# Kernel optimization log

Measured on AMD Instinct MI355X. Metric: run time of the kernel, lower is better.

Reference implementation:

```python
"""Hybrid autoregressive decoder trunk: DEPTH post-norm (DeepNorm) layers. Each layer runs a token mixer made of
parallel head groups (stick-breaking attention | multi-head latent attention | multi-scale retention) that all
read the same normalised stream through one combined input projection. The group outputs are concatenated and
passed through one output projection. A squared-ReLU MLP follows. 16 learned meta tokens are prepended before
layer 0 and dropped from the output.

Inputs:  x (BATCH, SEQ, D_MODEL) float32, meta_tokens (N_META, D_MODEL), per-layer stacked weights.
Output:  (BATCH, SEQ, D_MODEL) float32.
"""
import jax, jax.numpy as jnp
from jax import lax
import numpy as np

D_MODEL = 1024
BATCH = 8
SEQ = 4096
DEPTH = 4

N_META = 16
BLOCK = 128
N_PAD = (-N_META) % BLOCK

SB_HEADS = 8
SB_HEAD_DIM = 64
MLA_HEADS = 8
MLA_NOPE = 64
MLA_ROPE = 32
MLA_V = 64
MLA_Q_LORA = 384
MLA_KV_LORA = 256
RET_HEADS = 4
RET_QK = 64
RET_V = 128

D_SB = SB_HEADS * SB_HEAD_DIM
D_MLA = MLA_HEADS * MLA_V
D_RET = RET_HEADS * RET_V
D_MIX = D_SB + D_MLA + D_RET
D_FF = 4 * D_MODEL

IN_SIZES = (D_SB, D_SB, D_SB,
            MLA_Q_LORA, MLA_KV_LORA, MLA_ROPE,
            RET_HEADS * RET_QK, RET_HEADS * RET_QK, D_RET, D_RET)
IN_SPLITS = tuple(int(s) for s in np.cumsum(IN_SIZES)[:-1])
N_IN = int(sum(IN_SIZES))

ROPE_THETA = 10000.0
LN_EPS = 1e-5
DN_ALPHA = (2 * DEPTH) ** 0.25
DN_BETA = (8 * DEPTH) ** -0.25
RET_GAMMA = tuple(1.0 - 2.0 ** (-5 - h) for h in range(RET_HEADS))


def layer_norm(x, g, b):
    x32 = x.astype(jnp.float32)
    mu = jnp.mean(x32, -1, keepdims=True)
    var = jnp.mean(jnp.square(x32 - mu), -1, keepdims=True)
    y = (x32 - mu) * lax.rsqrt(var + LN_EPS)
    return (y * g.astype(jnp.float32) + b.astype(jnp.float32)).astype(x.dtype)


def rms_norm(x, g):
    x32 = x.astype(jnp.float32)
    y = x32 * lax.rsqrt(jnp.mean(jnp.square(x32), -1, keepdims=True) + LN_EPS)
    return (y * g.astype(jnp.float32)).astype(x.dtype)


def head_norm(y):
    y32 = y.astype(jnp.float32)
    mu = jnp.mean(y32, -1, keepdims=True)
    var = jnp.mean(jnp.square(y32 - mu), -1, keepdims=True)
    return (y32 - mu) * lax.rsqrt(var + LN_EPS)


def apply_rope(x, pos):
    half = x.shape[-1] // 2
    inv = ROPE_THETA ** (-jnp.arange(half, dtype=jnp.float32) / half)
    ang = pos[:, None] * inv[None, :]
    cos = jnp.cos(ang)[:, None, :]
    sin = jnp.sin(ang)[:, None, :]
    x1, x2 = x[..., :half], x[..., half:]
    return jnp.concatenate([x1 * cos - x2 * sin, x1 * sin + x2 * cos], -1).astype(x.dtype)


def stick_breaking_attention(q, k, v, valid):
    L, d = q.shape[1], q.shape[-1]
    scale = d ** -0.5
    outs = []
    for i in range(L // BLOCK):
        q0, q1 = i * BLOCK, (i + 1) * BLOCK
        z = jnp.einsum("bqhd,bkhd->bhqk", q[:, q0:q1], k[:, :q1]).astype(jnp.float32) * scale
        t_idx = jnp.arange(q0, q1)[:, None]
        s_idx = jnp.arange(q1)[None, :]
        mask = (s_idx < t_idx) & valid[None, :q1]
        log_beta = jnp.where(mask, jax.nn.log_sigmoid(z), -jnp.inf)
        log_keep = jnp.where(mask, jax.nn.log_sigmoid(-z), 0.0)
        incl = lax.cumsum(log_keep, axis=3, reverse=True)
        excl = jnp.concatenate([incl[..., 1:], jnp.zeros_like(incl[..., :1])], axis=-1)
        w = jnp.exp(log_beta + excl)
        outs.append(jnp.einsum("bhqk,bkhd->bqhd", w.astype(v.dtype), v[:, :q1]))
    return jnp.concatenate(outs, axis=1)


def mla_attention(q_nope, q_rope, k_nope, k_rope, v, valid):
    L = q_nope.shape[1]
    scale = (MLA_NOPE + MLA_ROPE) ** -0.5
    outs = []
    for i in range(L // BLOCK):
        q0, q1 = i * BLOCK, (i + 1) * BLOCK
        s = (jnp.einsum("bqhd,bkhd->bhqk", q_nope[:, q0:q1], k_nope[:, :q1])
             + jnp.einsum("bqhd,bkd->bhqk", q_rope[:, q0:q1], k_rope[:, :q1])).astype(jnp.float32) * scale
        t_idx = jnp.arange(q0, q1)[:, None]
        s_idx = jnp.arange(q1)[None, :]
        mask = (s_idx <= t_idx) & (valid[None, :q1] | (s_idx == t_idx))
        p = jax.nn.softmax(jnp.where(mask, s, -jnp.inf), axis=-1)
        outs.append(jnp.einsum("bhqk,bkhd->bqhd", p.astype(v.dtype), v[:, :q1]))
    return jnp.concatenate(outs, axis=1)


def multiscale_retention(q, k, v):
    B, L, H, dk = q.shape
    dv = v.shape[-1]
    n = L // BLOCK
    log_g = jnp.log(jnp.array(RET_GAMMA, jnp.float32))
    idx = jnp.arange(BLOCK, dtype=jnp.float32)
    diff = idx[:, None] - idx[None, :]
    d_in = jnp.where(diff[None] >= 0, jnp.exp(jnp.maximum(diff, 0.0)[None] * log_g[:, None, None]), 0.0)
    q_decay = jnp.exp((idx[:, None] + 1.0) * log_g[None, :])
    k_decay = jnp.exp((BLOCK - 1.0 - idx[:, None]) * log_g[None, :])
    c_decay = jnp.exp(BLOCK * log_g)

    def to_chunks(a):
        return jnp.moveaxis(a.astype(jnp.float32).reshape(B, n, BLOCK, H, a.shape[-1]), 1, 0)

    def step(state, inp):
        qc, kc, vc = inp
        inner = jnp.einsum("bqhd,bkhd->bhqk", qc, kc) * d_in[None]
        y = (jnp.einsum("bhqk,bkhe->bqhe", inner, vc)
             + jnp.einsum("bqhd,bhde->bqhe", qc, state) * q_decay[None, :, :, None])
        state = (state * c_decay[None, :, None, None]
                 + jnp.einsum("bkhd,bkhe->bhde", kc * k_decay[None, :, :, None], vc))
        return state, y

    state0 = jnp.zeros((B, H, dk, dv), jnp.float32)
    _, ys = lax.scan(step, state0, (to_chunks(q), to_chunks(k), to_chunks(v)))
    return jnp.moveaxis(ys, 0, 1).reshape(B, L, H, dv)


def hybrid_mixer(h, w_in, q_norm_g, kv_norm_g, w_uq, w_ukv, w_out, pos, valid):
    B, L, _ = h.shape
    proj = h @ w_in
    sb_q, sb_k, sb_v, c_q, c_kv, k_r, r_q, r_k, r_v, r_g = jnp.split(proj, IN_SPLITS, axis=-1)

    hs = lambda a, nh: a.reshape(B, L, nh, -1)
    out_a = stick_breaking_attention(hs(sb_q, SB_HEADS), hs(sb_k, SB_HEADS), hs(sb_v, SB_HEADS), valid)

    q = (rms_norm(c_q, q_norm_g) @ w_uq).reshape(B, L, MLA_HEADS, MLA_NOPE + MLA_ROPE)
    q_nope, q_rope = q[..., :MLA_NOPE], apply_rope(q[..., MLA_NOPE:], pos)
    kv = (rms_norm(c_kv, kv_norm_g) @ w_ukv).reshape(B, L, MLA_HEADS, MLA_NOPE + MLA_V)
    k_nope, v_b = kv[..., :MLA_NOPE], kv[..., MLA_NOPE:]
    k_rope = apply_rope(k_r[:, :, None, :], pos)[:, :, 0]
    out_b = mla_attention(q_nope, q_rope, k_nope, k_rope, v_b, valid)

    rq = apply_rope(hs(r_q, RET_HEADS), pos)
    rk = apply_rope(hs(r_k, RET_HEADS), pos) * (RET_QK ** -0.5)
    rk = jnp.where(valid[None, :, None, None], rk, jnp.zeros_like(rk))
    y_c = head_norm(multiscale_retention(rq, rk, hs(r_v, RET_HEADS))).reshape(B, L, D_RET)
    out_c = (jax.nn.silu(r_g.astype(jnp.float32)) * y_c).astype(h.dtype)

    mixed = jnp.concatenate([out_a.reshape(B, L, D_SB), out_b.reshape(B, L, D_MLA), out_c], axis=-1)
    return mixed @ w_out


def squared_relu_mlp(h, w1, w2):
    return jnp.square(jax.nn.relu(h @ w1)) @ w2


def setup_inputs(seed: int = 0) -> dict:
    key = jax.random.key(seed)
    ks = jax.random.split(key, 16)
    f32 = jnp.float32

    def nrm(k, shape, std):
        return jax.random.normal(k, shape, f32) * std

    return {
        "x": nrm(ks[0], (BATCH, SEQ, D_MODEL), 1.0),
        "meta_tokens": nrm(ks[1], (N_META, D_MODEL), 1.0),
        "ln_emb_g": 1.0 + nrm(ks[2], (D_MODEL,), 0.02),
        "ln_emb_b": nrm(ks[3], (D_MODEL,), 0.02),
        "w_in": nrm(ks[4], (DEPTH, D_MODEL, N_IN), D_MODEL ** -0.5),
        "mla_q_norm": 1.0 + nrm(ks[5], (DEPTH, MLA_Q_LORA), 0.02),
        "mla_kv_norm": 1.0 + nrm(ks[6], (DEPTH, MLA_KV_LORA), 0.02),
        "w_uq": nrm(ks[7], (DEPTH, MLA_Q_LORA, MLA_HEADS * (MLA_NOPE + MLA_ROPE)), MLA_Q_LORA ** -0.5),
        "w_ukv": nrm(ks[8], (DEPTH, MLA_KV_LORA, MLA_HEADS * (MLA_NOPE + MLA_V)), MLA_KV_LORA ** -0.5),
        "w_out": nrm(ks[9], (DEPTH, D_MIX, D_MODEL), DN_BETA * D_MIX ** -0.5),
        "ln1_g": 1.0 + nrm(ks[10], (DEPTH, D_MODEL), 0.02),
        "ln1_b": nrm(ks[11], (DEPTH, D_MODEL), 0.02),
        "w_ff1": nrm(ks[12], (DEPTH, D_MODEL, D_FF), D_MODEL ** -0.5),
        "w_ff2": nrm(ks[13], (DEPTH, D_FF, D_MODEL), DN_BETA * D_FF ** -0.5),
        "ln2_g": 1.0 + nrm(ks[14], (DEPTH, D_MODEL), 0.02),
        "ln2_b": nrm(ks[15], (DEPTH, D_MODEL), 0.02),
    }


def reference(x, meta_tokens, ln_emb_g, ln_emb_b, w_in, mla_q_norm, mla_kv_norm, w_uq, w_ukv, w_out,
              ln1_g, ln1_b, w_ff1, w_ff2, ln2_g, ln2_b):
    B, S, _ = x.shape
    meta = jnp.broadcast_to(meta_tokens[None].astype(x.dtype), (B, N_META, D_MODEL))
    pad = jnp.zeros((B, N_PAD, D_MODEL), x.dtype)
    h = jnp.concatenate([pad, meta, x], axis=1)
    L = h.shape[1]
    pos_i = jnp.arange(L) - N_PAD
    valid = pos_i >= 0
    pos = pos_i.astype(jnp.float32)
    h = layer_norm(h, ln_emb_g, ln_emb_b)
    for l in range(DEPTH):
        mix = hybrid_mixer(h, w_in[l], mla_q_norm[l], mla_kv_norm[l], w_uq[l], w_ukv[l], w_out[l], pos, valid)
        h = layer_norm(DN_ALPHA * h + mix, ln1_g[l], ln1_b[l])
        h = layer_norm(DN_ALPHA * h + squared_relu_mlp(h, w_ff1[l], w_ff2[l]), ln2_g[l], ln2_b[l])
    return h[:, N_PAD + N_META:]
```

## Files before the change

### kernel.hip

```cpp
#include <hip/hip_runtime.h>
#include <hip/hip_cooperative_groups.h>
#include <cstdio>
#include <cstdint>
namespace cg = cooperative_groups;
#ifndef MK_SPLIT
#define MK_SPLIT 0
#endif
namespace pg8 {
#define PG8_LAS __attribute__((address_space(3)))
typedef unsigned short bf16_t;
typedef short bf16x8 __attribute__((ext_vector_type(8)));
typedef float f32x4 __attribute__((ext_vector_type(4)));
typedef unsigned u32x4 __attribute__((ext_vector_type(4)));
constexpr int BM = 256, BK = 64, HALF = 128, HTB = HALF * BK * 2  , STAGE_BYTES = 8 * HTB, NXCD = 8, WGM = 8;

__host__ __device__ __forceinline__ int lds_byte(int r, int c) { const int st = (r >> 4) * 2 + (c >> 5), rr = r & 15, cc = c & 31, ob = rr * 64 + cc * 2; return st * 1024 + (ob ^ (((ob >> 9) & 1) << 5)); }
__host__ __device__ __forceinline__ void stage_rc(int b, int& R, int& C) { const int st = b / 1024, sb = b % 1024, swz = sb ^ (((sb >> 9) & 1) << 5); R = (st >> 1) * 16 + swz / 64; C = (st & 1) * 32 + (swz % 64) / 2; }
__host__ __device__ __forceinline__ int perm32(int rho) { const int n = rho >> 4, i = rho & 15; return 8 * (i >> 2) + 4 * n + (i & 3); }

struct Unit { int pm, pn, kt0; };
struct Gemm { const bf16_t* A; const bf16_t* Bt; int M, N, K, ld; };

struct StaticOrder {
    int nM, nN, nwg, G, c;
    __host__ __device__ void init(int M, int N, int G_, int c_) { nM = M / BM; nN = N / BM; nwg = nM * nN; G = G_; c = c_; }
    __host__ __device__ bool next(int i, Unit& u) const {
        const long L = (long)i * G + c; if (L >= nwg) return false;
        int wgid = (int)L; { const int q = nwg / NXCD, r = nwg % NXCD, xcd = wgid % NXCD, off = wgid / NXCD; wgid = (xcd < r ? xcd * (q + 1) : r * (q + 1) + (xcd - r) * q) + off; }
        const int nig = WGM * nN, gid = wgid / nig, fm = gid * WGM, gsz = (nM - fm) < WGM ? (nM - fm) : WGM;
        u.pm = fm + ((wgid % nig) % gsz); u.pn = (wgid % nig) / gsz; u.kt0 = 0; return true;
    }
    __device__ __forceinline__ void a_ready(const Unit&) const {}
    __device__ __forceinline__ void done(const Unit&) const {}
};
template <class Epi, class Sched, bool ALIGN_EPI = false, bool SP2 = false>
__device__ __forceinline__ void gemm_phase(PG8_LAS unsigned char* lds, const Gemm g, const Sched& S, const Epi& E) {
    int tid_l = threadIdx.x; asm volatile("" : "+v"(tid_l));
// ... 108 lines not shown
#undef PG8_LDA
#undef PG8_LDB
#undef PG8_MMA
#undef PG8_WAIT_V
#undef PG8_WAIT_L
#undef PG8_BAR
#undef PG8_SCHED
}
}

constexpr int BATCH = 8, SEQ = 4096, DM = 1024, DEPTH = 4, NPAD = 112, LSEQ = 4224, MROWS = BATCH * LSEQ;
constexpr int NIN_LOG = 3744, NIN = 3840, DFF = 4096, DMIX = 1536;
constexpr float LN_EPS = 1e-5f, DN_ALPHA = 1.681792830507429f;
constexpr int NWAVES = 8, NTHREADS = 512;
constexpr int LDS_BYTES = 147456;
constexpr int NPHASES = 1 + 8 * DEPTH;

typedef unsigned short bf16;
typedef float f32x4 __attribute__((ext_vector_type(4)));
typedef float f32x2 __attribute__((ext_vector_type(2)));
typedef float f32x16 __attribute__((ext_vector_type(16)));
typedef short bf16x8 __attribute__((ext_vector_type(8)));
typedef unsigned u32x2 __attribute__((ext_vector_type(2)));
typedef unsigned u32x4 __attribute__((ext_vector_type(4)));
typedef __bf16 bf16x2_t __attribute__((ext_vector_type(2)));
#define LAS __attribute__((address_space(3)))

constexpr size_t MiB = 1u << 20;
constexpr size_t WS_H = 0, WS_HB = 132 * MiB, WS_W = 198 * MiB, WS_MISC = 226 * MiB, WS_B = 230 * MiB, WS_PART = 494 * MiB, WS_END = 510 * MiB;
constexpr size_t W_IN = 0, W_UQ = W_IN + (size_t)NIN * 1024 * 2, W_UKV = W_UQ + (size_t)768 * 384 * 2, W_OUT = W_UKV + (size_t)1024 * 256 * 2,
                 W_FF1 = W_OUT + (size_t)1024 * 1536 * 2, W_FF2 = W_FF1 + (size_t)4096 * 1024 * 2, W_TOTAL = W_FF2 + (size_t)1024 * 4096 * 2;
static_assert(W_TOTAL <= 28 * MiB, "weights region");
constexpr size_t MISC_CTL = 0, CTL_BYTES = 65536, MISC_TAB64 = 65536, MISC_TAB32 = MISC_TAB64 + (size_t)LSEQ * 32 * 8, MISC_SSQ = MISC_TAB32 + (size_t)LSEQ * 16 * 8,
                 MISC_END = MISC_SSQ + (size_t)DEPTH * 2 * MROWS * 4;
static_assert(MISC_END <= 4 * MiB, "misc region");
constexpr size_t B_MIX = 0, B_KSB = 99 * MiB, B_VTSB = 132 * MiB, B_RQ = 165 * MiB, B_RK = B_RQ + 33 * MiB / 2, B_RVT = 198 * MiB, B_KN = 231 * MiB, B_U = 0;
constexpr size_t O_VTMLA = 0, O_CQ = 33 * MiB, O_CKV = O_CQ + (size_t)MROWS * 384 * 2, O_QR = O_CKV + (size_t)MROWS * 256 * 2, O_KR = O_QR + (size_t)MROWS * 256 * 2, O_END = O_KR + (size_t)MROWS * 32 * 2;
constexpr size_t O_DT = 93 * MiB, O_RKT = 109 * MiB;
static_assert(O_END <= O_DT && O_RKT + (size_t)MROWS * 256 * 2 <= 128 * MiB, "d_out scratch");

__device__ __forceinline__ unsigned f2bf(float f) { unsigned u = __builtin_bit_cast(unsigned, f); return (u + 0x7fffu + ((u >> 16) & 1u)) >> 16; }
__device__ __forceinline__ unsigned cvtpk(float lo, float hi) { f32x2 v = {lo, hi}; bf16x2_t b = __builtin_convertvector(v, bf16x2_t); return __builtin_bit_cast(unsigned, b); }
__device__ __forceinline__ float bf2f(unsigned short b) { return __builtin_bit_cast(float, (unsigned)b << 16); }
__device__ __forceinline__ float ex2(float x) { return __builtin_amdgcn_exp2f(x); }
__device__ __forceinline__ float wave_sum(float v) {
#pragma unroll
    for (int o = 1; o < 64; o <<= 1) v += __shfl_xor(v, o);
    return v;
}
__device__ __forceinline__ float ret_lg(int h) {
    return h == 0 ? -0.04580368961312479f : h == 1 ? -0.02272007650008353f : h == 2 ? -0.011315313227834146f : -0.005646563141142063f;
}

struct Ptrs {
    const float* in[16]; float* out; unsigned char* ws;
    float* H; bf16* HB; bf16* Win; bf16* Wuq; bf16* Wukv; bf16* Wout; bf16* W1; bf16* W2;
    unsigned* ctl; f32x2* tab64; f32x2* tab32; float* ssq;
    bf16 *MIX, *KSB, *VTSB, *RQ, *RK, *RVT, *KN, *U, *VTMLA, *CQ, *CKV, *QR, *KR, *RKT; float* DT;
};

#define GAS __attribute__((address_space(1)))
__device__ __forceinline__ void fill_ptrs(Ptrs& P, unsigned char* wsl_, float* outl_) {
    unsigned char* wsl = (unsigned char*)(GAS unsigned char*)wsl_; float* outl = (float*)(GAS float*)outl_;
    P.out = outl; P.ws = wsl;
    P.H = (float*)(wsl + WS_H); P.HB = (bf16*)(wsl + WS_HB);
    unsigned char* wb = wsl + WS_W;
    P.Win = (bf16*)(wb + W_IN); P.Wuq = (bf16*)(wb + W_UQ); P.Wukv = (bf16*)(wb + W_UKV); P.Wout = (bf16*)(wb + W_OUT); P.W1 = (bf16*)(wb + W_FF1); P.W2 = (bf16*)(wb + W_FF2);
    unsigned char* mb = wsl + WS_MISC;
    P.ctl = (unsigned*)(mb + MISC_CTL); P.tab64 = (f32x2*)(mb + MISC_TAB64); P.tab32 = (f32x2*)(mb + MISC_TAB32); P.ssq = (float*)(mb + MISC_SSQ);
    unsigned char* bb = wsl + WS_B;
    P.MIX = (bf16*)(bb + B_MIX); P.KSB = (bf16*)(bb + B_KSB); P.VTSB = (bf16*)(bb + B_VTSB); P.RQ = (bf16*)(bb + B_RQ); P.RK = (bf16*)(bb + B_RK); P.RVT = (bf16*)(bb + B_RVT);
    P.KN = (bf16*)(bb + B_KN); P.U = (bf16*)(bb + B_U);
    unsigned char* ob = (unsigned char*)outl;
    P.VTMLA = (bf16*)(ob + O_VTMLA); P.CQ = (bf16*)(ob + O_CQ); P.CKV = (bf16*)(ob + O_CKV); P.QR = (bf16*)(ob + O_QR); P.KR = (bf16*)(ob + O_KR); P.RKT = (bf16*)(ob + O_RKT); P.DT = (float*)(ob + O_DT);
}
#define EPI_PTRS Ptrs P; { size_t z_ = 0; asm volatile("" : "+s"(z_)); fill_ptrs(P, ws_ + z_, out_ + z_); } \
                 float* ssq_q = P.ssq + (size_t)(2 * layer_) * MROWS; float* ssq_kv = ssq_q + MROWS; (void)ssq_q; (void)ssq_kv;
using pg8::Unit;
#define EPI_ROWS_BEGIN  _Pragma("unroll") for (int ai = 0; ai < 2; ++ai) _Pragma("unroll") for (int m = 0; m < 4; ++m) { const int row = u.pm * 256 + ai * 128 + wr * 64 + m * 16 + fr; const int cl = wc * 32 + fq * 4; (void)cl;
#define EPI_ROWS_END    asm volatile("" ::: "memory"); }
#define EPI_COLS_BEGIN  _Pragma("unroll") for (int bj = 0; bj < 2; ++bj) _Pragma("unroll") for (int n = 0; n < 2; ++n) { const int co = bj * 128 + n * 16; const int c = co + cl; (void)c; const f32x4 v = acc[ai][bj][m][n];
#define EPI_COLS_END    }

__device__ __forceinline__ void st_bf4(bf16* p, f32x4 v) { u32x2 w; w.x = cvtpk(v[0], v[1]); w.y = cvtpk(v[2], v[3]); *(u32x2*)p = w; }

struct EpiIn {
    static constexpr bool PERM = false, AFTER_DRAIN = false;
    unsigned char* ws_; float* out_; int layer_;
    __device__ __forceinline__ void plain(const f32x4 (&acc)[2][2][4][2], const Unit& u, int wr, int wc, int fr, int fq, bf16* dst, int ld, int col0) const {
        EPI_ROWS_BEGIN
            bf16* rp = dst + (unsigned)(row * ld + col0 + cl);
            EPI_COLS_BEGIN st_bf4(rp + co, v); EPI_COLS_END
        EPI_ROWS_END
    }
    template <int HD> __device__ __forceinline__ void transposed(const f32x4 (&acc)[2][2][4][2], const Unit& u, int wr, int wc, int fr, int fq, bf16* dst, int cc0) const {
        constexpr int NH = 512 / HD;
        EPI_ROWS_BEGIN
            const int b = row / LSEQ, t = row - b * LSEQ;
            EPI_COLS_BEGIN
                const int cc = cc0 + c, head = cc / HD, d = cc % HD;
                bf16* q = dst + ((size_t)(b * NH + head) * HD + d) * LSEQ + t;
                q[0] = (bf16)f2bf(v[0]); q[LSEQ] = (bf16)f2bf(v[1]); q[2 * LSEQ] = (bf16)f2bf(v[2]); q[3 * LSEQ] = (bf16)f2bf(v[3]);
            EPI_COLS_END
        EPI_ROWS_END
    }
    __device__ __forceinline__ void withssq(const f32x4 (&acc)[2][2][4][2], const Unit& u, int wr, int wc, int fr, int fq, bf16* dst, int ld, int col0, float* ssq, int nbj) const {
        EPI_ROWS_BEGIN
            float s = 0.f; bf16* rp = dst + (unsigned)(row * ld + col0 + cl);
#pragma unroll
            for (int bj = 0; bj < 2; ++bj) if (bj < nbj) {
#pragma unroll
                for (int n = 0; n < 2; ++n) { const f32x4 v = acc[ai][bj][m][n];
                    st_bf4(rp + bj * 128 + n * 16, v); s += (v[0] * v[0] + v[1] * v[1]) + (v[2] * v[2] + v[3] * v[3]); } }
            s += __shfl_xor(s, 16); s += __shfl_xor(s, 32);
            if (fq == 0) atomicAdd(ssq + row, s);
        EPI_ROWS_END
    }
    template <bool ISK> __device__ __forceinline__ void rope64(const Ptrs& P, const f32x4 (&acc)[2][2][4][2], const Unit& u, int wr, int wc, int fr, int fq, bf16* dst) const {
        EPI_ROWS_BEGIN
            const int b = row / LSEQ, t = row - b * LSEQ; const int d0 = 16 * (wc & 1) + 4 * fq;
            const f32x4* tp = (const f32x4*)(P.tab64 + (size_t)t * 32 + d0); const f32x4 cs0 = tp[0], cs1 = tp[1];
#pragma unroll
            for (int bj = 0; bj < 2; ++bj) { const int hd = 2 * bj + (wc >> 1); const f32x4 x1 = acc[ai][bj][m][0], x2 = acc[ai][bj][m][1];
                float f;
                if (ISK) f = (t >= NPAD) ? ex2(-(float)(t & 63) * ret_lg(hd)) : 0.f; else f = ex2((float)(t & 31) * ret_lg(hd));
                f32x4 o1, o2;
                o1[0] = (x1[0] * cs0[0] - x2[0] * cs0[1]) * f; o2[0] = (x1[0] * cs0[1] + x2[0] * cs0[0]) * f;
                o1[1] = (x1[1] * cs0[2] - x2[1] * cs0[3]) * f; o2[1] = (x1[1] * cs0[3] + x2[1] * cs0[2]) * f;
                o1[2] = (x1[2] * cs1[0] - x2[2] * cs1[1]) * f; o2[2] = (x1[2] * cs1[1] + x2[2] * cs1[0]) * f;
                o1[3] = (x1[3] * cs1[2] - x2[3] * cs1[3]) * f; o2[3] = (x1[3] * cs1[3] + x2[3] * cs1[2]) * f;
                bf16* q = dst + (size_t)row * 256 + 64 * hd + d0; st_bf4(q, o1); st_bf4(q + 32, o2);
                if (ISK) { bf16* qt = P.RKT + ((size_t)(b * 4 + hd) * 64 + d0) * LSEQ + t;
#pragma unroll
                    for (int j = 0; j < 4; ++j) { qt[(size_t)j * LSEQ] = (bf16)f2bf(o1[j]); qt[(size_t)(32 + j) * LSEQ] = (bf16)f2bf(o2[j]); } } }
        EPI_ROWS_END
    }
    __device__ __forceinline__ void operator()(const f32x4 (&acc)[2][2][4][2], const Unit& u, int wr, int wc, int fr, int fq) const {
        const int pn = u.pn; EPI_PTRS
        if (pn < 2) plain(acc, u, wr, wc, fr, fq, P.MIX, DMIX, pn * 256);
        else if (pn < 4) plain(acc, u, wr, wc, fr, fq, P.KSB, 512, (pn - 2) * 256);
        else if (pn < 6) transposed<64>(acc, u, wr, wc, fr, fq, P.VTSB, (pn - 4) * 256);
        else if (pn == 6) rope64<false>(P, acc, u, wr, wc, fr, fq, P.RQ);
        else if (pn == 7) rope64<true>(P, acc, u, wr, wc, fr, fq, P.RK);
        else if (pn < 10) transposed<128>(acc, u, wr, wc, fr, fq, P.RVT, (pn - 8) * 256);
        else if (pn < 12) plain(acc, u, wr, wc, fr, fq, P.MIX, DMIX, 1024 + (pn - 10) * 256);
        else if (pn == 12) withssq(acc, u, wr, wc, fr, fq, P.CKV, 256, 0, ssq_kv, 2);
        else if (pn == 13) withssq(acc, u, wr, wc, fr, fq, P.CQ, 384, 0, ssq_q, 2);
        else {
            withssq(acc, u, wr, wc, fr, fq, P.CQ, 384, 256, ssq_q, 1);
            if (wc == 0) {
                EPI_ROWS_BEGIN
                    const int b = row / LSEQ, t = row - b * LSEQ;
                    const f32x4* tp = (const f32x4*)(P.tab32 + (size_t)t * 16 + 4 * fq); const f32x4 cs0 = tp[0], cs1 = tp[1];
                    const f32x4 x1 = acc[ai][1][m][0], x2 = acc[ai][1][m][1]; f32x4 o1, o2;
                    o1[0] = x1[0] * cs0[0] - x2[0] * cs0[1]; o2[0] = x1[0] * cs0[1] + x2[0] * cs0[0];
                    o1[1] = x1[1] * cs0[2] - x2[1] * cs0[3]; o2[1] = x1[1] * cs0[3] + x2[1] * cs0[2];
                    o1[2] = x1[2] * cs1[0] - x2[2] * cs1[1]; o2[2] = x1[2] * cs1[1] + x2[2] * cs1[0];
                    o1[3] = x1[3] * cs1[2] - x2[3] * cs1[3]; o2[3] = x1[3] * cs1[3] + x2[3] * cs1[2];
                    bf16* q = P.KR + (size_t)row * 32 + 4 * fq; st_bf4(q, o1); st_bf4(q + 16, o2);
                EPI_ROWS_END
            }
        }
    }
};

struct EpiUq {
    static constexpr bool PERM = false, AFTER_DRAIN = false;
    unsigned char* ws_; float* out_; int layer_;
    __device__ __forceinline__ void operator()(const f32x4 (&acc)[2][2][4][2], const Unit& u, int wr, int wc, int fr, int fq) const {
        const int pn = u.pn; EPI_PTRS
        if (pn < 2) {
            EPI_ROWS_BEGIN
                const float ri = 1.0f / sqrtf(ssq_q[row] * (1.0f / 384.0f) + LN_EPS);
                bf16* rp = P.MIX + (unsigned)(row * DMIX + 512 + pn * 256 + cl);
                EPI_COLS_BEGIN st_bf4(rp + co, v * ri); EPI_COLS_END
            EPI_ROWS_END
        } else {
            EPI_ROWS_BEGIN
                const float ri = 1.0f / sqrtf(ssq_q[row] * (1.0f / 384.0f) + LN_EPS);
                const int b = row / LSEQ, t = row - b * LSEQ;
                const f32x4* tp = (const f32x4*)(P.tab32 + (size_t)t * 16 + 4 * fq); const f32x4 cs0 = tp[0], cs1 = tp[1];
#pragma unroll
                for (int bj = 0; bj < 2; ++bj) { const int head = 4 * bj + wc; const f32x4 x1 = acc[ai][bj][m][0] * ri, x2 = acc[ai][bj][m][1] * ri; f32x4 o1, o2;
                    o1[0] = x1[0] * cs0[0] - x2[0] * cs0[1]; o2[0] = x1[0] * cs0[1] + x2[0] * cs0[0];
                    o1[1] = x1[1] * cs0[2] - x2[1] * cs0[3]; o2[1] = x1[1] * cs0[3] + x2[1] * cs0[2];
                    o1[2] = x1[2] * cs1[0] - x2[2] * cs1[1]; o2[2] = x1[2] * cs1[1] + x2[2] * cs1[0];
                    o1[3] = x1[3] * cs1[2] - x2[3] * cs1[3]; o2[3] = x1[3] * cs1[3] + x2[3] * cs1[2];
                    bf16* q = P.QR + (size_t)row * 256 + 32 * head + 4 * fq; st_bf4(q, o1); st_bf4(q + 16, o2); }
            EPI_ROWS_END
        }
    }
};

struct EpiUkv {
    static constexpr bool PERM = false, AFTER_DRAIN = false;
    unsigned char* ws_; float* out_; int layer_;
    __device__ __forceinline__ void operator()(const f32x4 (&acc)[2][2][4][2], const Unit& u, int wr, int wc, int fr, int fq) const {
        const int pn = u.pn; EPI_PTRS
        if (pn < 2) {
            EPI_ROWS_BEGIN
                const float ri = 1.0f / sqrtf(ssq_kv[row] * (1.0f / 256.0f) + LN_EPS);
                bf16* rp = P.KN + (unsigned)(row * 512 + pn * 256 + cl);
                EPI_COLS_BEGIN st_bf4(rp + co, v * ri); EPI_COLS_END
            EPI_ROWS_END
        } else {
            EPI_ROWS_BEGIN
                const float ri = 1.0f / sqrtf(ssq_kv[row] * (1.0f / 256.0f) + LN_EPS);
                const int b = row / LSEQ, t = row - b * LSEQ;
                EPI_COLS_BEGIN
                    const int cc = (pn - 2) * 256 + c, head = cc >> 6, d = cc & 63;
                    bf16* q = P.VTMLA + ((size_t)(b * 8 + head) * 64 + d) * LSEQ + t;
                    q[0] = (bf16)f2bf(v[0] * ri); q[LSEQ] = (bf16)f2bf(v[1] * ri); q[2 * LSEQ] = (bf16)f2bf(v[2] * ri); q[3 * LSEQ] = (bf16)f2bf(v[3] * ri);
                EPI_COLS_END
            EPI_ROWS_END
        }
    }
};

struct EpiRes {
    static constexpr bool PERM = true, AFTER_DRAIN = false;
    float* H;
    __device__ __forceinline__ void operator()(const f32x4 (&acc)[2][2][4][2], const Unit& u, int wr, int wc, int fr, int fq) const {
        EPI_ROWS_BEGIN
            float* rp = H + (unsigned)(row * DM + u.pn * 256 + wc * 32 + fq * 8);
#pragma unroll
            for (int bj = 0; bj < 2; ++bj) { f32x4* q = (f32x4*)(rp + bj * 128); const f32x4 h0 = q[0], h1 = q[1];
                q[0] = h0 * DN_ALPHA + acc[ai][bj][m][0]; q[1] = h1 * DN_ALPHA + acc[ai][bj][m][1]; }
        EPI_ROWS_END
    }
};

struct EpiFf1 {
    static constexpr bool PERM = true, AFTER_DRAIN = false;
    bf16* U;
    __device__ __forceinline__ void operator()(const f32x4 (&acc)[2][2][4][2], const Unit& u, int wr, int wc, int fr, int fq) const {
        EPI_ROWS_BEGIN
            bf16* rp = U + (unsigned)(row * DFF + u.pn * 256 + wc * 32 + fq * 8);
#pragma unroll
            for (int bj = 0; bj < 2; ++bj) { f32x4 a0 = acc[ai][bj][m][0], a1 = acc[ai][bj][m][1];
#pragma unroll
                for (int j = 0; j < 4; ++j) { a0[j] = fmaxf(a0[j], 0.f); a1[j] = fmaxf(a1[j], 0.f); }
                a0 = a0 * a0; a1 = a1 * a1;
                *(u32x4*)(rp + bj * 128) = (u32x4){cvtpk(a0[0], a0[1]), cvtpk(a0[2], a0[3]), cvtpk(a1[0], a1[1]), cvtpk(a1[2], a1[3])}; }
        EPI_ROWS_END
    }
};

constexpr int TAIL_PM0 = 128, TAIL_ROW0 = TAIL_PM0 * 256, NSPLIT = 4;
struct EpiPart {
    static constexpr bool PERM = true, AFTER_DRAIN = false;
    float* PART; int ktper;
    __device__ __forceinline__ void operator()(const f32x4 (&acc)[2][2][4][2], const Unit& u, int wr, int wc, int fr, int fq) const {
        float* slab = PART + (size_t)(u.kt0 / ktper) * (1024 * 1024);
        EPI_ROWS_BEGIN
            float* rp = slab + (unsigned)((row - TAIL_ROW0) * DM + u.pn * 256 + wc * 32 + fq * 8);
#pragma unroll
            for (int bj = 0; bj < 2; ++bj) { f32x4* q = (f32x4*)(rp + bj * 128); q[0] = acc[ai][bj][m][0]; q[1] = acc[ai][bj][m][1]; }
        EPI_ROWS_END
    }
};
// ... 343 lines not shown
        if (r < I_OUT) { conv_item<0>(w_out, 1536, 1024, 1024, nullptr, P.Wout, scr, r, lane); continue; } r -= I_OUT;
        if (r < I_1) { conv_item<0>(w1, 1024, 4096, 4096, nullptr, P.W1, scr, r, lane); continue; } r -= I_1;
        conv_item<0>(w2, 4096, 1024, 1024, nullptr, P.W2, scr, r, lane);
    }
}
__device__ __forceinline__ void ln_regs(f32x4 (&v)[4], const float* g, const float* bta, int lane) {
    float s = 0.f;
#pragma unroll
    for (int j = 0; j < 4; ++j) s += (v[j][0] + v[j][1]) + (v[j][2] + v[j][3]);
    const float mean = wave_sum(s) * (1.f / DM); float s2 = 0.f;
#pragma unroll
    for (int j = 0; j < 4; ++j) { v[j] = v[j] - mean; s2 += (v[j][0] * v[j][0] + v[j][1] * v[j][1]) + (v[j][2] * v[j][2] + v[j][3] * v[j][3]); }
    const float rstd = 1.f / sqrtf(wave_sum(s2) * (1.f / DM) + LN_EPS);
#pragma unroll
    for (int j = 0; j < 4; ++j) { const f32x4 gg = ((const f32x4*)g)[64 * j + lane], bb = ((const f32x4*)bta)[64 * j + lane]; v[j] = v[j] * rstd * gg + bb; }
}
__device__ __forceinline__ void store_h_hb(const Ptrs& P, int row, const f32x4 (&v)[4], int lane, bool write_h) {
#pragma unroll
    for (int j = 0; j < 4; ++j) {
        if (write_h) ((f32x4*)(P.H + (size_t)row * DM))[64 * j + lane] = v[j];
        u32x2 w; w.x = cvtpk(v[j][0], v[j][1]); w.y = cvtpk(v[j][2], v[j][3]); ((u32x2*)(P.HB + (size_t)row * DM))[64 * j + lane] = w; }
}
__device__ __forceinline__ void phase_prep(const Ptrs& P, LAS unsigned char* lds, int gw, int NGW, int wave, int lane) {
    convert_weights(P, 0, lds, gw, NGW, wave, lane);
    const int gt = gw * 64 + lane, NGT = NGW * 64;
    for (int i = gt; i < LSEQ * 48; i += NGT) {
        const int t = i / 48, k = i % 48; const float pos = (float)(t - NPAD);
        const float inv = (k < 32) ? ex2(-(float)k * (13.287712379549449f / 32.0f)) : ex2(-(float)(k - 32) * (13.287712379549449f / 16.0f));
        const float ang = pos * inv;
        double rev = (double)ang * 0.15915494309189535; rev -= floor(rev); const float fr = (float)rev;
        const f32x2 cs = {__builtin_amdgcn_cosf(fr), __builtin_amdgcn_sinf(fr)};
        if (k < 32) P.tab64[(size_t)t * 32 + k] = cs; else P.tab32[(size_t)t * 16 + (k - 32)] = cs;
    }
    for (int i = gt; i < DEPTH * 2 * MROWS; i += NGT) P.ssq[i] = 0.f;
    const float* x = P.in[0]; const float* meta = P.in[1]; const float* g = P.in[2]; const float* bta = P.in[3];
    for (int row = gw; row < MROWS; row += NGW) {
        const int b = row / LSEQ, t = row - b * LSEQ; f32x4 v[4];
#pragma unroll
        for (int j = 0; j < 4; ++j) {
            if (t < NPAD) v[j] = (f32x4){0.f, 0.f, 0.f, 0.f};
            else if (t < 128) v[j] = ((const f32x4*)(meta + (size_t)(t - NPAD) * DM))[64 * j + lane];
            else v[j] = ((const f32x4*)(x + ((size_t)b * SEQ + (t - 128)) * DM))[64 * j + lane]; }
        ln_regs(v, g, bta, lane);
        store_h_hb(P, row, v, lane, true);
    }
}
__device__ __forceinline__ void ln_store(const Ptrs& P, int row, const f32x4 (&v)[4], int lane, bool final_out) {
    if (!final_out) store_h_hb(P, row, v, lane, true);
    else { const int b = row / LSEQ, t = row - b * LSEQ;
        if (t >= 128) {
#pragma unroll
            for (int j = 0; j < 4; ++j) ((f32x4*)(P.out + ((size_t)b * SEQ + (t - 128)) * DM))[64 * j + lane] = v[j]; } }
}
__device__ __forceinline__ void phase_ln(const Ptrs& P, const float* g, const float* bta, bool final_out, int gw, int NGW, int lane) {
    int row = gw;
    for (; row + NGW < TAIL_ROW0; row += 2 * NGW) {
        f32x4 va[4], vb[4];
#pragma unroll
        for (int j = 0; j < 4; ++j) { va[j] = ((const f32x4*)(P.H + (size_t)row * DM))[64 * j + lane]; vb[j] = ((const f32x4*)(P.H + (size_t)(row + NGW) * DM))[64 * j + lane]; }
        ln_regs(va, g, bta, lane); ln_regs(vb, g, bta, lane);
        ln_store(P, row, va, lane, final_out); ln_store(P, row + NGW, vb, lane, final_out);
    }
    for (; row < MROWS; row += NGW) {
        f32x4 v[4];
#pragma unroll
        for (int j = 0; j < 4; ++j) v[j] = ((const f32x4*)(P.H + (size_t)row * DM))[64 * j + lane];
        if (row >= TAIL_ROW0) {
            const float* part = (const float*)(P.ws + WS_PART) + (size_t)(row - TAIL_ROW0) * DM;
#pragma unroll
            for (int j = 0; j < 4; ++j) { f32x4 sacc = ((const f32x4*)part)[64 * j + lane];
#pragma unroll
                for (int ks = 1; ks < NSPLIT; ++ks) sacc += ((const f32x4*)(part + (size_t)ks * 1024 * 1024))[64 * j + lane];
                v[j] = v[j] * DN_ALPHA + sacc; }
        }
        ln_regs(v, g, bta, lane);
        if (!final_out) store_h_hb(P, row, v, lane, true);
        else { const int b = row / LSEQ, t = row - b * LSEQ;
            if (t >= 128) {
#pragma unroll
                for (int j = 0; j < 4; ++j) ((f32x4*)(P.out + ((size_t)b * SEQ + (t - 128)) * DM))[64 * j + lane] = v[j]; } }
    }
}

#define XB_TMO      128
#define XB_XCNT(j)  (256  + 64 * (j))
#define XB_XSUB(j)  (1280 + 64 * (j))
#define XB_XGEN(j)  (2304 + 64 * (j))
#define XB_TOP      3328
#define XB_TOPGEN   3392
#define XCD_BAR_WORDS 3456
#define XB_SPIN_CAP (1u << 18)

// ... 34 lines not shown
        unsigned* bar = b.bar;
        __builtin_amdgcn_s_waitcnt(0);
        unsigned nloc = b.st[0], nx = b.st[1];
        if (nloc == 0u) { xcd_barrier_complete(bar, b.x, nloc, nx); b.st[0] = nloc; b.st[1] = nx; }
        const unsigned old = xb_add(&bar[XB_XSUB(b.x)], 1u);
        const unsigned gen = old / nloc;
        if (old + 1u == (gen + 1u) * nloc) {
            __builtin_amdgcn_fence(__ATOMIC_RELEASE, "agent");
            asm volatile("s_waitcnt vmcnt(0)" ::: "memory");
            const unsigned og = xb_add(&bar[XB_TOP], 1u);
            const unsigned tg = og / nx;
            if (og + 1u == (tg + 1u) * nx) xb_add(&bar[XB_TOPGEN], 1u);
            else XB_SPIN(xb_ld(&bar[XB_TOPGEN]) == tg, bar);
            __builtin_amdgcn_fence(__ATOMIC_ACQUIRE, "agent");
            xb_add(&bar[XB_XGEN(b.x)], 1u);
            asm volatile("s_waitcnt vmcnt(0)" ::: "memory");
        } else {
            XB_SPIN(xb_ld(&bar[XB_XGEN(b.x)]) == gen, bar);
            __builtin_amdgcn_fence(__ATOMIC_ACQUIRE, "agent");
            asm volatile("s_waitcnt vmcnt(0)" ::: "memory");
        }
    }
    __syncthreads();
}

struct Args { const float* in[16]; float* out; unsigned char* ws; int ph_lo, ph_hi; };
static_assert(sizeof(Args) == 16 * 8 + 8 + 8 + 8, "Args has no padding");

template <class Epi>
__device__ __forceinline__ void run_gemm(LAS unsigned char* lds, const bf16* A, const bf16* Bt, int N, int K, const Epi& E, int rot = 0) {
    pg8::Gemm g{A, Bt, MROWS, N, K, K}; pg8::StaticOrder S; S.init(MROWS, N, (int)gridDim.x, ((int)blockIdx.x + rot) % (int)gridDim.x);
    pg8::gemm_phase<Epi, pg8::StaticOrder, true, true>(lds, g, S, E);
}
__device__ __forceinline__ void run_gemm_res(LAS unsigned char* lds, const bf16* A, const bf16* Bt, int K, float* H, float* PART) {
    const int rot = ((int)blockIdx.x + 128) % (int)gridDim.x;
    { EpiPart E{PART, K / 64 / NSPLIT}; pg8::Gemm g{A, Bt, MROWS, 1024, K / NSPLIT, K}; TailOrder S{(int)gridDim.x, rot, K / 64 / NSPLIT};
      pg8::gemm_phase<EpiPart, TailOrder, true, true>(lds, g, S, E); }
    { EpiRes E{H}; pg8::Gemm g{A, Bt, TAIL_ROW0, 1024, K, K}; pg8::StaticOrder S; S.init(TAIL_ROW0, 1024, (int)gridDim.x, (int)blockIdx.x);
      pg8::gemm_phase<EpiRes, pg8::StaticOrder, true, true>(lds, g, S, E); }
}

__global__ void __launch_bounds__(NTHREADS, 2) mk_fwd(Args a) {
    extern __shared__ __attribute__((aligned(16))) unsigned char lds_raw[];
    LAS unsigned char* lds = (LAS unsigned char*)lds_raw;
    volatile LAS unsigned* MISC = (volatile LAS unsigned*)(lds + 143360);
    if (threadIdx.x < 32) MISC[threadIdx.x] = 0u;
    __syncthreads();
    XcdBarrier xbar = xcd_barrier_post((unsigned*)(a.ws + WS_MISC + MISC_CTL) + 4096, MISC + 8);
    for (int ph = a.ph_lo; ph < a.ph_hi; ++ph) {
        int tid_l = threadIdx.x; asm volatile("" : "+v"(tid_l));
        const int tid = tid_l, lane = tid & 63, wave = __builtin_amdgcn_readfirstlane(tid >> 6);
        const int gw = (int)blockIdx.x * NWAVES + wave, NGW = (int)gridDim.x * NWAVES;
    size_t zoff = 0; asm volatile("" : "+s"(zoff));
    Ptrs P;
#pragma unroll
    for (int i = 0; i < 16; ++i) P.in[i] = a.in[i] + zoff;
    unsigned char* wsl = a.ws + zoff; float* outl = a.out + zoff;
    fill_ptrs(P, wsl, outl);
        if (ph == 0) phase_prep(P, lds, gw, NGW, wave, lane);
        else {
            const int l = (ph - 1) >> 3, s = (ph - 1) & 7;
            if (s == 0) {
#ifndef NO_IN
 EpiIn E{wsl, outl, l}; run_gemm(lds, P.HB, P.Win, NIN, 1024, E);
#endif
 }
            else if (s == 1) {
#ifndef NO_U
 { EpiUq E{wsl, outl, l}; run_gemm(lds, P.CQ, P.Wuq, 768, 384, E); } { EpiUkv E{wsl, outl, l}; run_gemm(lds, P.CKV, P.Wukv, 1024, 256, E, 104); }
 att::ret_state_jobs(P);
#endif
 }
            else if (s == 2) {
#ifndef NO_ATT
#ifdef PROBE_ATT
 const int nrep = 2 + (int)P.ctl[1];
#else
 const int nrep = 1;
#endif
 for (int rep = 0; rep < nrep; ++rep) att::phase(P, lds, P.ctl + 64 * (l + 1 + 8 * rep), rep == nrep - 1);
#endif
 }
            else if (s == 3) {
#ifndef NO_RES
 run_gemm_res(lds, P.MIX, P.Wout, 1536, P.H, (float*)(wsl + WS_PART));
#endif
 }
            else if (s == 4) phase_ln(P, P.in[10] + l * DM, P.in[11] + l * DM, false, gw, NGW, lane);
            else if (s == 5) {
#ifndef NO_FF
 EpiFf1 E{P.U};
#ifdef PROBE_FF1
 const int nrep1 = 2 + (int)P.ctl[1];
#else
 const int nrep1 = 1;
#endif
 for (int rep = 0; rep < nrep1; ++rep) run_gemm(lds, P.HB, P.W1, 4096, 1024, E);
#endif
 }
            else if (s == 6) {
#ifndef NO_RES
 run_gemm_res(lds, P.U, P.W2, 4096, P.H, (float*)(wsl + WS_PART));
#endif
 }
            else { if (l + 1 < DEPTH) convert_weights(P, l + 1, lds, gw, NGW, wave, lane);
                   phase_ln(P, P.in[14] + l * DM, P.in[15] + l * DM, l + 1 == DEPTH, gw, NGW, lane); }
        }
#ifndef T_NOSYNC
        if (ph + 1 < a.ph_hi) { if (ph == a.ph_lo) cg::this_grid().sync(); else xcd_barrier(xbar); }
#ifdef PROBE_SYNC
        if (ph + 1 < a.ph_hi) { cg::this_grid().sync(); cg::this_grid().sync(); }
#endif
#endif
    }
}

extern "C" void kernel_launch(void* const* d_in, const int* in_sizes, int n_in, void* d_out, int out_size, void* d_ws, size_t ws_size, hipStream_t stream) {
    static int grid = 0;
    if (grid == 0) {
        if (n_in != 16 || in_sizes[0] != BATCH * SEQ * DM || out_size != BATCH * SEQ * DM || ws_size < WS_END) {
            fprintf(stderr, "kernel_launch: unexpected shapes (n_in %d, in0 %d, out %d, ws %zu, need %zu); nothing launched\n", n_in, n_in > 0 ? in_sizes[0] : -1, out_size, ws_size, (size_t)WS_END); grid = -1; return; }
        int dev = 0, cus = 0, per_cu = 0;
        if (hipGetDevice(&dev) != hipSuccess || hipDeviceGetAttribute(&cus, hipDeviceAttributeMultiprocessorCount, dev) != hipSuccess) { grid = -1; return; }
        if (hipFuncSetAttribute((const void*)mk_fwd, hipFuncAttributeMaxDynamicSharedMemorySize, LDS_BYTES) != hipSuccess) { fprintf(stderr, "kernel_launch: hipFuncSetAttribute failed\n"); grid = -1; return; }
        if (hipOccupancyMaxActiveBlocksPerMultiprocessor(&per_cu, (const void*)mk_fwd, NTHREADS, LDS_BYTES) != hipSuccess || per_cu < 1) { fprintf(stderr, "kernel_launch: occupancy query says %d\n", per_cu); per_cu = 1; }
        (void)hipGetLastError();
        grid = cus * 1;
    }
    if (grid < 0) return;
    (void)hipMemsetAsync((char*)d_ws + WS_MISC + MISC_CTL, 0, CTL_BYTES, stream);
    Args a{};
    for (int i = 0; i < 16; ++i) a.in[i] = (const float*)d_in[i];
    a.out = (float*)d_out; a.ws = (unsigned char*)d_ws;
#if MK_SPLIT
    for (int ph = 0; ph < NPHASES; ++ph) { a.ph_lo = ph; a.ph_hi = ph + 1; hipLaunchKernelGGL(mk_fwd, dim3(grid), dim3(NTHREADS), LDS_BYTES, stream, a); }
#else
    a.ph_lo = 0; a.ph_hi = NPHASES;
    void* args[] = {&a};
    hipError_t e = hipLaunchCooperativeKernel((const void*)mk_fwd, dim3(grid), dim3(NTHREADS), args, LDS_BYTES, stream);
// ... 4 lines not shown
```

Before: 7.776 ms.

## Stage residual GEMM output in bf16 and fold residual add into layernorm; drop ssq atomics

Residual GEMMs (out-proj and FF2) now write their result as bf16 into a temporary buffer (reusing HB) instead of doing a read-modify-write of the fp32 hidden state. The following layernorm phase performs alpha*H + T itself. This cuts fp32 traffic in the GEMM epilogue at the cost of bf16 rounding of the residual branch. Separately, the per-row sum-of-squares for the MLA q/kv RMS norms now goes into per-wave slots that consumers sum, replacing atomics and the zeroing pass.

```diff
diff --git a/kernel.hip b/kernel.hip
--- a/kernel.hip
+++ b/kernel.hip
@@ -1,8 +1,12 @@
+#define TMASK 255
 #include <hip/hip_runtime.h>
 #include <hip/hip_cooperative_groups.h>
 #include <cstdio>
 #include <cstdint>
 namespace cg = cooperative_groups;
+#ifndef TMASK
+#define TMASK 0
+#endif
 #ifndef MK_SPLIT
 #define MK_SPLIT 0
 #endif
@@ -177,7 +181,7 @@
                  W_FF1 = W_OUT + (size_t)1024 * 1536 * 2, W_FF2 = W_FF1 + (size_t)4096 * 1024 * 2, W_TOTAL = W_FF2 + (size_t)1024 * 4096 * 2;
 static_assert(W_TOTAL <= 28 * MiB, "weights region");
 constexpr size_t MISC_CTL = 0, CTL_BYTES = 65536, MISC_TAB64 = 65536, MISC_TAB32 = MISC_TAB64 + (size_t)LSEQ * 32 * 8, MISC_SSQ = MISC_TAB32 + (size_t)LSEQ * 16 * 8,
-                 MISC_END = MISC_SSQ + (size_t)DEPTH * 2 * MROWS * 4;
+                 MISC_END = MISC_SSQ + (size_t)12 * MROWS * 4;
 static_assert(MISC_END <= 4 * MiB, "misc region");
 constexpr size_t B_MIX = 0, B_KSB = 99 * MiB, B_VTSB = 132 * MiB, B_RQ = 165 * MiB, B_RK = B_RQ + 33 * MiB / 2, B_RVT = 198 * MiB, B_KN = 231 * MiB, B_U = 0;
 constexpr size_t O_VTMLA = 0, O_CQ = 33 * MiB, O_CKV = O_CQ + (size_t)MROWS * 384 * 2, O_QR = O_CKV + (size_t)MROWS * 256 * 2, O_KR = O_QR + (size_t)MROWS * 256 * 2, O_END = O_KR + (size_t)MROWS * 32 * 2;
@@ -220,7 +224,7 @@
     P.VTMLA = (bf16*)(ob + O_VTMLA); P.CQ = (bf16*)(ob + O_CQ); P.CKV = (bf16*)(ob + O_CKV); P.QR = (bf16*)(ob + O_QR); P.KR = (bf16*)(ob + O_KR); P.RKT = (bf16*)(ob + O_RKT); P.DT = (float*)(ob + O_DT);
 }
 #define EPI_PTRS Ptrs P; { size_t z_ = 0; asm volatile("" : "+s"(z_)); fill_ptrs(P, ws_ + z_, out_ + z_); } \
-                 float* ssq_q = P.ssq + (size_t)(2 * layer_) * MROWS; float* ssq_kv = ssq_q + MROWS; (void)ssq_q; (void)ssq_kv;
+                 float* ssq_q = P.ssq; float* ssq_kv = P.ssq + (size_t)8 * MROWS; (void)ssq_q; (void)ssq_kv; (void)layer_;
 using pg8::Unit;
 #define EPI_ROWS_BEGIN  _Pragma("unroll") for (int ai = 0; ai < 2; ++ai) _Pragma("unroll") for (int m = 0; m < 4; ++m) { const int row = u.pm * 256 + ai * 128 + wr * 64 + m * 16 + fr; const int cl = wc * 32 + fq * 4; (void)cl;
 #define EPI_ROWS_END    asm volatile("" ::: "memory"); }
@@ -249,7 +253,7 @@
             EPI_COLS_END
         EPI_ROWS_END
     }
-    __device__ __forceinline__ void withssq(const f32x4 (&acc)[2][2][4][2], const Unit& u, int wr, int wc, int fr, int fq, bf16* dst, int ld, int col0, float* ssq, int nbj) const {
+    __device__ __forceinline__ void withssq(const f32x4 (&acc)[2][2][4][2], const Unit& u, int wr, int wc, int fr, int fq, bf16* dst, int ld, int col0, float* ssq, int nbj, int nslot, int slot0) const {
         EPI_ROWS_BEGIN
             float s = 0.f; bf16* rp = dst + (unsigned)(row * ld + col0 + cl);
 #pragma unroll
@@ -258,7 +262,7 @@
                 for (int n = 0; n < 2; ++n) { const f32x4 v = acc[ai][bj][m][n];
                     st_bf4(rp + bj * 128 + n * 16, v); s += (v[0] * v[0] + v[1] * v[1]) + (v[2] * v[2] + v[3] * v[3]); } }
             s += __shfl_xor(s, 16); s += __shfl_xor(s, 32);
-            if (fq == 0) atomicAdd(ssq + row, s);
+            if (fq == 0) ssq[(unsigned)(row * nslot + slot0 + wc)] = s;
         EPI_ROWS_END
     }
     template <bool ISK> __device__ __forceinline__ void rope64(const Ptrs& P, const f32x4 (&acc)[2][2][4][2], const Unit& u, int wr, int wc, int fr, int fq, bf16* dst) const {
@@ -289,10 +293,10 @@
         else if (pn == 7) rope64<true>(P, acc, u, wr, wc, fr, fq, P.RK);
         else if (pn < 10) transposed<128>(acc, u, wr, wc, fr, fq, P.RVT, (pn - 8) * 256);
         else if (pn < 12) plain(acc, u, wr, wc, fr, fq, P.MIX, DMIX, 1024 + (pn - 10) * 256);
-        else if (pn == 12) withssq(acc, u, wr, wc, fr, fq, P.CKV, 256, 0, ssq_kv, 2);
-        else if (pn == 13) withssq(acc, u, wr, wc, fr, fq, P.CQ, 384, 0, ssq_q, 2);
+        else if (pn == 12) withssq(acc, u, wr, wc, fr, fq, P.CKV, 256, 0, ssq_kv, 2, 4, 0);
+        else if (pn == 13) withssq(acc, u, wr, wc, fr, fq, P.CQ, 384, 0, ssq_q, 2, 8, 0);
         else {
-            withssq(acc, u, wr, wc, fr, fq, P.CQ, 384, 256, ssq_q, 1);
+            withssq(acc, u, wr, wc, fr, fq, P.CQ, 384, 256, ssq_q, 1, 8, 4);
             if (wc == 0) {
                 EPI_ROWS_BEGIN
                     const int b = row / LSEQ, t = row - b * LSEQ;
@@ -316,13 +320,13 @@
         const int pn = u.pn; EPI_PTRS
         if (pn < 2) {
             EPI_ROWS_BEGIN
-                const float ri = 1.0f / sqrtf(ssq_q[row] * (1.0f / 384.0f) + LN_EPS);
+                const f32x4 sa_ = *(const f32x4*)(ssq_q + (size_t)row * 8), sb_ = *(const f32x4*)(ssq_q + (size_t)row * 8 + 4); const float ri = 1.0f / sqrtf((((sa_[0] + sa_[1]) + (sa_[2] + sa_[3])) + ((sb_[0] + sb_[1]) + (sb_[2] + sb_[3]))) * (1.0f / 384.0f) + LN_EPS);
                 bf16* rp = P.MIX + (unsigned)(row * DMIX + 512 + pn * 256 + cl);
                 EPI_COLS_BEGIN st_bf4(rp + co, v * ri); EPI_COLS_END
             EPI_ROWS_END
         } else {
             EPI_ROWS_BEGIN
-                const float ri = 1.0f / sqrtf(ssq_q[row] * (1.0f / 384.0f) + LN_EPS);
+                const f32x4 sa_ = *(const f32x4*)(ssq_q + (size_t)row * 8), sb_ = *(const f32x4*)(ssq_q + (size_t)row * 8 + 4); const float ri = 1.0f / sqrtf((((sa_[0] + sa_[1]) + (sa_[2] + sa_[3])) + ((sb_[0] + sb_[1]) + (sb_[2] + sb_[3]))) * (1.0f / 384.0f) + LN_EPS);
                 const int b = row / LSEQ, t = row - b * LSEQ;
                 const f32x4* tp = (const f32x4*)(P.tab32 + (size_t)t * 16 + 4 * fq); const f32x4 cs0 = tp[0], cs1 = tp[1];
 #pragma unroll
@@ -344,13 +348,13 @@
         const int pn = u.pn; EPI_PTRS
         if (pn < 2) {
             EPI_ROWS_BEGIN
-                const float ri = 1.0f / sqrtf(ssq_kv[row] * (1.0f / 256.0f) + LN_EPS);
+                const f32x4 sa_ = *(const f32x4*)(ssq_kv + (size_t)row * 4); const float ri = 1.0f / sqrtf(((sa_[0] + sa_[1]) + (sa_[2] + sa_[3])) * (1.0f / 256.0f) + LN_EPS);
                 bf16* rp = P.KN + (unsigned)(row * 512 + pn * 256 + cl);
                 EPI_COLS_BEGIN st_bf4(rp + co, v * ri); EPI_COLS_END
             EPI_ROWS_END
         } else {
             EPI_ROWS_BEGIN
-                const float ri = 1.0f / sqrtf(ssq_kv[row] * (1.0f / 256.0f) + LN_EPS);
+                const f32x4 sa_ = *(const f32x4*)(ssq_kv + (size_t)row * 4); const float ri = 1.0f / sqrtf(((sa_[0] + sa_[1]) + (sa_[2] + sa_[3])) * (1.0f / 256.0f) + LN_EPS);
                 const int b = row / LSEQ, t = row - b * LSEQ;
                 EPI_COLS_BEGIN
                     const int cc = (pn - 2) * 256 + c, head = cc >> 6, d = cc & 63;
@@ -371,6 +375,19 @@
 #pragma unroll
             for (int bj = 0; bj < 2; ++bj) { f32x4* q = (f32x4*)(rp + bj * 128); const f32x4 h0 = q[0], h1 = q[1];
                 q[0] = h0 * DN_ALPHA + acc[ai][bj][m][0]; q[1] = h1 * DN_ALPHA + acc[ai][bj][m][1]; }
+        EPI_ROWS_END
+    }
+};
+
+struct EpiResT {
+    static constexpr bool PERM = true, AFTER_DRAIN = false;
+    bf16* T;
+    __device__ __forceinline__ void operator()(const f32x4 (&acc)[2][2][4][2], const Unit& u, int wr, int wc, int fr, int fq) const {
+        EPI_ROWS_BEGIN
+            bf16* rp = T + (unsigned)(row * DM + u.pn * 256 + wc * 32 + fq * 8);
+#pragma unroll
+            for (int bj = 0; bj < 2; ++bj) { const f32x4 a0 = acc[ai][bj][m][0], a1 = acc[ai][bj][m][1];
+                *(u32x4*)(rp + bj * 128) = (u32x4){cvtpk(a0[0], a0[1]), cvtpk(a0[2], a0[3]), cvtpk(a1[0], a1[1]), cvtpk(a1[2], a1[3])}; }
         EPI_ROWS_END
     }
 };
@@ -780,7 +797,6 @@
         const f32x2 cs = {__builtin_amdgcn_cosf(fr), __builtin_amdgcn_sinf(fr)};
         if (k < 32) P.tab64[(size_t)t * 32 + k] = cs; else P.tab32[(size_t)t * 16 + (k - 32)] = cs;
     }
-    for (int i = gt; i < DEPTH * 2 * MROWS; i += NGT) P.ssq[i] = 0.f;
     const float* x = P.in[0]; const float* meta = P.in[1]; const float* g = P.in[2]; const float* bta = P.in[3];
     for (int row = gw; row < MROWS; row += NGW) {
         const int b = row / LSEQ, t = row - b * LSEQ; f32x4 v[4];
@@ -800,12 +816,18 @@
 #pragma unroll
             for (int j = 0; j < 4; ++j) ((f32x4*)(P.out + ((size_t)b * SEQ + (t - 128)) * DM))[64 * j + lane] = v[j]; } }
 }
-__device__ __forceinline__ void phase_ln(const Ptrs& P, const float* g, const float* bta, bool final_out, int gw, int NGW, int lane) {
+__device__ __forceinline__ void phase_ln(const Ptrs& P, const bf16* T, const float* g, const float* bta, bool final_out, int gw, int NGW, int lane) {
     int row = gw;
     for (; row + NGW < TAIL_ROW0; row += 2 * NGW) {
         f32x4 va[4], vb[4];
 #pragma unroll
         for (int j = 0; j < 4; ++j) { va[j] = ((const f32x4*)(P.H + (size_t)row * DM))[64 * j + lane]; vb[j] = ((const f32x4*)(P.H + (size_t)(row + NGW) * DM))[64 * j + lane]; }
+        if (T) {
+#pragma unroll
+            for (int j = 0; j < 4; ++j) { const u32x2 t0 = ((const u32x2*)(T + (size_t)row * DM))[64 * j + lane], t1 = ((const u32x2*)(T + (size_t)(row + NGW) * DM))[64 * j + lane];
+                va[j] = va[j] * DN_ALPHA + (f32x4){__builtin_bit_cast(float, t0.x << 16), __builtin_bit_cast(float, t0.x & 0xffff0000u), __builtin_bit_cast(float, t0.y << 16), __builtin_bit_cast(float, t0.y & 0xffff0000u)};
+                vb[j] = vb[j] * DN_ALPHA + (f32x4){__builtin_bit_cast(float, t1.x << 16), __builtin_bit_cast(float, t1.x & 0xffff0000u), __builtin_bit_cast(float, t1.y << 16), __builtin_bit_cast(float, t1.y & 0xffff0000u)}; }
+        }
         ln_regs(va, g, bta, lane); ln_regs(vb, g, bta, lane);
         ln_store(P, row, va, lane, final_out); ln_store(P, row + NGW, vb, lane, final_out);
     }
@@ -906,11 +928,13 @@
     pg8::Gemm g{A, Bt, MROWS, N, K, K}; pg8::StaticOrder S; S.init(MROWS, N, (int)gridDim.x, ((int)blockIdx.x + rot) % (int)gridDim.x);
     pg8::gemm_phase<Epi, pg8::StaticOrder, true, true>(lds, g, S, E);
 }
-__device__ __forceinline__ void run_gemm_res(LAS unsigned char* lds, const bf16* A, const bf16* Bt, int K, float* H, float* PART) {
+__device__ __forceinline__ void run_gemm_res(LAS unsigned char* lds, const bf16* A, const bf16* Bt, int K, float* H, float* PART, bf16* T) {
     const int rot = ((int)blockIdx.x + 128) % (int)gridDim.x;
     { EpiPart E{PART, K / 64 / NSPLIT}; pg8::Gemm g{A, Bt, MROWS, 1024, K / NSPLIT, K}; TailOrder S{(int)gridDim.x, rot, K / 64 / NSPLIT};
       pg8::gemm_phase<EpiPart, TailOrder, true, true>(lds, g, S, E); }
-    { EpiRes E{H}; pg8::Gemm g{A, Bt, TAIL_ROW0, 1024, K, K}; pg8::StaticOrder S; S.init(TAIL_ROW0, 1024, (int)gridDim.x, (int)blockIdx.x);
+    if (T) { EpiResT E{T}; pg8::Gemm g{A, Bt, TAIL_ROW0, 1024, K, K}; pg8::StaticOrder S; S.init(TAIL_ROW0, 1024, (int)gridDim.x, (int)blockIdx.x);
+      pg8::gemm_phase<EpiResT, pg8::StaticOrder, true, true>(lds, g, S, E); }
+    else { EpiRes E{H}; pg8::Gemm g{A, Bt, TAIL_ROW0, 1024, K, K}; pg8::StaticOrder S; S.init(TAIL_ROW0, 1024, (int)gridDim.x, (int)blockIdx.x);
       pg8::gemm_phase<EpiRes, pg8::StaticOrder, true, true>(lds, g, S, E); }
 }
 
@@ -957,10 +981,10 @@
  }
             else if (s == 3) {
 #ifndef NO_RES
- run_gemm_res(lds, P.MIX, P.Wout, 1536, P.H, (float*)(wsl + WS_PART));
+ run_gemm_res(lds, P.MIX, P.Wout, 1536, P.H, (float*)(wsl + WS_PART), ((TMASK >> (2 * l)) & 1) ? P.HB : nullptr);
 #endif
  }
-            else if (s == 4) phase_ln(P, P.in[10] + l * DM, P.in[11] + l * DM, false, gw, NGW, lane);
+            else if (s == 4) phase_ln(P, ((TMASK >> (2 * l)) & 1) ? P.HB : nullptr, P.in[10] + l * DM, P.in[11] + l * DM, false, gw, NGW, lane);
             else if (s == 5) {
 #ifndef NO_FF
  EpiFf1 E{P.U};
@@ -974,11 +998,11 @@
  }
             else if (s == 6) {
 #ifndef NO_RES
- run_gemm_res(lds, P.U, P.W2, 4096, P.H, (float*)(wsl + WS_PART));
+ run_gemm_res(lds, P.U, P.W2, 4096, P.H, (float*)(wsl + WS_PART), ((TMASK >> (2 * l + 1)) & 1) ? P.HB : nullptr);
 #endif
  }
             else { if (l + 1 < DEPTH) convert_weights(P, l + 1, lds, gw, NGW, wave, lane);
-                   phase_ln(P, P.in[14] + l * DM, P.in[15] + l * DM, l + 1 == DEPTH, gw, NGW, lane); }
+                   phase_ln(P, ((TMASK >> (2 * l + 1)) & 1) ? P.HB : nullptr, P.in[14] + l * DM, P.in[15] + l * DM, l + 1 == DEPTH, gw, NGW, lane); }
         }
 #ifndef T_NOSYNC
         if (ph + 1 < a.ph_hi) { if (ph == a.ph_lo) cg::this_grid().sync(); else xcd_barrier(xbar); }
```

Result: no change. 7.631 ms (-1.9%).
